# Performance work log

Hardware: AMD Instinct MI355X
Metric: run time of the kernel (lower is better)

The kernel has to match this reference:

```python
"""Hybrid chunk-causal streaming-encoder trunk: DEPTH layers of
[adaLN-modulated RMSNorm -> three parallel token mixers (forgetting attention,
multi-head latent attention, stick-breaking attention) -> per-branch projection
to D_MODEL -> per-channel sigmoid-gated merge -> output projection -> gated residual]
followed by [adaLN-modulated RMSNorm -> SwiGLU FFN -> gated residual], then a final RMSNorm.

Inputs:  x (BATCH, SEQ, D_MODEL) float32, c (BATCH, D_MODEL) float32,
         positions (BATCH, SEQ) int32 absolute frame indices, plus per-layer weights.
Output:  (BATCH, SEQ, D_MODEL).
"""
import jax, jax.numpy as jnp
from jax import lax
import numpy as np

D_MODEL = 1024
BATCH = 8
SEQ = 4096
DEPTH = 2

CHUNK = 64
Q_BLOCK = 128
EPS = 1e-6
HEAD_DIM = 64
FOX_HEADS = 8
FOX_W = FOX_HEADS * HEAD_DIM
SB_HEADS = 8
SB_W = SB_HEADS * HEAD_DIM
MLA_HEADS = 8
MLA_Q_RANK = 384
MLA_KV_RANK = 256
MLA_NOPE = 64
MLA_ROPE = 32
MLA_V = 64
MLA_W = MLA_HEADS * MLA_V
ROPE_BASE = 10000.0
N_BRANCH = 3
D_FF = -(-8 * D_MODEL // (3 * 256)) * 256

SPLIT_WIDTHS = (3 * FOX_W, FOX_HEADS, MLA_Q_RANK, MLA_KV_RANK, MLA_ROPE, 3 * SB_W, N_BRANCH * D_MODEL)
IN_WIDTH = int(sum(SPLIT_WIDTHS))
SPLIT_POINTS = [int(p) for p in np.cumsum(SPLIT_WIDTHS)[:-1]]


def rms_norm(x, g):
    xf = x.astype(jnp.float32)
    y = xf * lax.rsqrt(jnp.mean(xf * xf, axis=-1, keepdims=True) + EPS)
    return (y * g.astype(jnp.float32)).astype(x.dtype)


def rope_tables(positions, dim):
    half = dim // 2
    inv = ROPE_BASE ** (-jnp.arange(half, dtype=jnp.float32) / half)
    ang = positions.astype(jnp.float32)[..., None] * inv
    return jnp.cos(ang), jnp.sin(ang)


def apply_rope(x, cos, sin):
    x1, x2 = jnp.split(x.astype(jnp.float32), 2, axis=-1)
    out = jnp.concatenate([x1 * cos - x2 * sin, x1 * sin + x2 * cos], axis=-1)
    return out.astype(x.dtype)


def to_heads(t, n_heads):
    b, s, w = t.shape
    return t.reshape(b, s, n_heads, w // n_heads).transpose(0, 2, 1, 3)


def merge_heads(t):
    b, h, s, d = t.shape
    return t.transpose(0, 2, 1, 3).reshape(b, s, h * d)


def to_blocks(t):
    b, h, s = t.shape[:3]
    t = t.reshape((b, h, s // Q_BLOCK, Q_BLOCK) + t.shape[3:])
    return jnp.moveaxis(t, 2, 0)


def from_blocks(t):
    nb, b, h, qb = t.shape[:4]
    return jnp.moveaxis(t, 0, 2).reshape((b, h, nb * qb) + t.shape[4:])


def fox_attention(q, k, v, log_f):
    s = q.shape[2]
    scale = q.shape[-1] ** -0.5
    cum = jnp.cumsum(log_f, axis=-1)
    kpos = jnp.arange(s)
    starts = jnp.arange(s // Q_BLOCK) * Q_BLOCK

    def block(args):
        qb, fq, start = args
        qpos = start + jnp.arange(Q_BLOCK)
        logits = jnp.einsum('bhqd,bhkd->bhqk', qb, k, preferred_element_type=jnp.float32) * scale
        logits = logits + fq[..., None] - cum[..., None, :]
        logits = jnp.where(kpos[None, :] <= qpos[:, None], logits, -jnp.inf)
        p = jax.nn.softmax(logits, axis=-1)
        return jnp.einsum('bhqk,bhkd->bhqd', p.astype(v.dtype), v)

    return from_blocks(lax.map(block, (to_blocks(q), to_blocks(cum), starts)))


def mla_attention(q_nope, q_rope, k_nope, k_rope, v):
    s = q_nope.shape[2]
    scale = (MLA_NOPE + MLA_ROPE) ** -0.5
    kchunk = jnp.arange(s) // CHUNK
    starts = jnp.arange(s // Q_BLOCK) * Q_BLOCK

    def block(args):
        qn, qr, start = args
        qchunk = (start + jnp.arange(Q_BLOCK)) // CHUNK
        logits = (jnp.einsum('bhqn,bhkn->bhqk', qn, k_nope, preferred_element_type=jnp.float32)
                  + jnp.einsum('bhqr,bkr->bhqk', qr, k_rope, preferred_element_type=jnp.float32)) * scale
        logits = jnp.where(kchunk[None, :] <= qchunk[:, None], logits, -jnp.inf)
        p = jax.nn.softmax(logits, axis=-1)
        return jnp.einsum('bhqk,bhkv->bhqv', p.astype(v.dtype), v)

    return from_blocks(lax.map(block, (to_blocks(q_nope), to_blocks(q_rope), starts)))


def stick_breaking_attention(q, k, v):
    s = q.shape[2]
    scale = q.shape[-1] ** -0.5
    kpos = jnp.arange(s)
    starts = jnp.arange(s // Q_BLOCK) * Q_BLOCK

    def block(args):
        qb, start = args
        qpos = start + jnp.arange(Q_BLOCK)
        mask = kpos[None, :] < qpos[:, None]
        z = jnp.einsum('bhqd,bhkd->bhqk', qb, k, preferred_element_type=jnp.float32) * scale
        log_beta = jax.nn.log_sigmoid(z)
        log_keep = jnp.where(mask, jax.nn.log_sigmoid(-z), 0.0)
        suffix = lax.cumsum(log_keep, axis=3, reverse=True) - log_keep
        a = jnp.where(mask, jnp.exp(log_beta + suffix), 0.0)
        return jnp.einsum('bhqk,bhkd->bhqd', a.astype(v.dtype), v)

    return from_blocks(lax.map(block, (to_blocks(q), starts)))


def setup_inputs(seed: int = 0) -> dict:
    key = jax.random.key(seed)
    ks = jax.random.split(key, 24)

    def nrm(k, shape, fan_in, gain=1.0):
        return jax.random.normal(k, shape, jnp.float32) * (gain * fan_in ** -0.5)

    def gain(k, shape):
        return 1.0 + 0.1 * jax.random.normal(k, shape, jnp.float32)

    x = jax.random.normal(ks[0], (BATCH, SEQ, D_MODEL), jnp.float32)
    c = jax.random.normal(ks[1], (BATCH, D_MODEL), jnp.float32)
    offs = jax.random.randint(ks[2], (BATCH, 1), 0, 10000, dtype=jnp.int32)
    positions = jnp.arange(SEQ, dtype=jnp.int32)[None, :] + offs
    return {
        "x": x,
        "c": c,
        "positions": positions,
        "g_mix": gain(ks[3], (DEPTH, D_MODEL)),
        "w_ada": nrm(ks[4], (DEPTH, D_MODEL, 6 * D_MODEL), D_MODEL, 0.5),
        "b_ada": 0.01 * jax.random.normal(ks[5], (DEPTH, 6 * D_MODEL), jnp.float32),
        "w_in": nrm(ks[6], (DEPTH, D_MODEL, IN_WIDTH), D_MODEL),
        "b_fox_f": jax.random.uniform(ks[7], (DEPTH, FOX_HEADS), jnp.float32, 1.0, 5.0),
        "g_mla_q": gain(ks[8], (DEPTH, MLA_Q_RANK)),
        "w_mla_uq": nrm(ks[9], (DEPTH, MLA_Q_RANK, MLA_HEADS * (MLA_NOPE + MLA_ROPE)), MLA_Q_RANK),
        "g_mla_kv": gain(ks[10], (DEPTH, MLA_KV_RANK)),
        "w_mla_ukv": nrm(ks[11], (DEPTH, MLA_KV_RANK, MLA_HEADS * (MLA_NOPE + MLA_V)), MLA_KV_RANK),
        "w_o_fox": nrm(ks[12], (DEPTH, FOX_W, D_MODEL), FOX_W),
        "w_o_mla": nrm(ks[13], (DEPTH, MLA_W, D_MODEL), MLA_W),
        "w_o_sb": nrm(ks[14], (DEPTH, SB_W, D_MODEL), SB_W),
        "w_out": nrm(ks[15], (DEPTH, D_MODEL, D_MODEL), D_MODEL),
        "g_ffn": gain(ks[16], (DEPTH, D_MODEL)),
        "w_ffn_gate": nrm(ks[17], (DEPTH, D_MODEL, D_FF), D_MODEL),
        "w_ffn_up": nrm(ks[18], (DEPTH, D_MODEL, D_FF), D_MODEL),
        "w_ffn_down": nrm(ks[19], (DEPTH, D_FF, D_MODEL), D_FF),
        "g_final": gain(ks[20], (D_MODEL,)),
    }


def reference(x, c, positions, g_mix, w_ada, b_ada, w_in, b_fox_f, g_mla_q, w_mla_uq, g_mla_kv,
              w_mla_ukv, w_o_fox, w_o_mla, w_o_sb, w_out, g_ffn, w_ffn_gate, w_ffn_up, w_ffn_down,
              g_final):
    b, s, d = x.shape
    cos, sin = rope_tables(positions, MLA_ROPE)
    cond = jax.nn.silu(c)
    for l in range(DEPTH):
        mod = (cond @ w_ada[l] + b_ada[l]).reshape(b, 6, d)
        sh_a, sc_a, gt_a, sh_f, sc_f, gt_f = [mod[:, i, None, :] for i in range(6)]

        u = rms_norm(x, g_mix[l]) * (1 + sc_a) + sh_a
        proj = u @ w_in[l]
        fox_qkv, fox_f, mla_ql, mla_kvl, mla_kr, sb_qkv, gate_logit = jnp.split(proj, SPLIT_POINTS, axis=-1)

        fq, fk, fv = [to_heads(t, FOX_HEADS) for t in jnp.split(fox_qkv, 3, axis=-1)]
        log_f = jax.nn.log_sigmoid((fox_f + b_fox_f[l]).astype(jnp.float32)).transpose(0, 2, 1)
        y_fox = merge_heads(fox_attention(fq, fk, fv, log_f))

        cq = rms_norm(mla_ql, g_mla_q[l])
        q = to_heads(cq @ w_mla_uq[l], MLA_HEADS)
        q_nope = q[..., :MLA_NOPE]
        q_rope = apply_rope(q[..., MLA_NOPE:], cos[:, None], sin[:, None])
        ckv = rms_norm(mla_kvl, g_mla_kv[l])
        kv = to_heads(ckv @ w_mla_ukv[l], MLA_HEADS)
        k_nope, mla_v = kv[..., :MLA_NOPE], kv[..., MLA_NOPE:]
        k_rope = apply_rope(mla_kr, cos, sin)
        y_mla = merge_heads(mla_attention(q_nope, q_rope, k_nope, k_rope, mla_v))

        sq, sk, sv = [to_heads(t, SB_HEADS) for t in jnp.split(sb_qkv, 3, axis=-1)]
        y_sb = merge_heads(stick_breaking_attention(sq, sk, sv))

        g = jax.nn.sigmoid(gate_logit.astype(jnp.float32)).astype(x.dtype).reshape(b, s, N_BRANCH, d)
        merged = (g[:, :, 0] * (y_fox @ w_o_fox[l])
                  + g[:, :, 1] * (y_mla @ w_o_mla[l])
                  + g[:, :, 2] * (y_sb @ w_o_sb[l]))
        x = x + gt_a * (merged @ w_out[l])

        u = rms_norm(x, g_ffn[l]) * (1 + sc_f) + sh_f
        h = jax.nn.silu(u @ w_ffn_gate[l]) * (u @ w_ffn_up[l])
        x = x + gt_f * (h @ w_ffn_down[l])
    return rms_norm(x, g_final)
```

## Files before the change

kernel.hip:

```cpp
#include <hip/hip_runtime.h>
#include <hip/hip_cooperative_groups.h>
#include <cstdint>
#include <cstdio>
namespace cg = cooperative_groups;

#ifndef MEGA
#define MEGA 1
#endif

typedef unsigned short bf16_t;
typedef short bf16x8 __attribute__((ext_vector_type(8)));
typedef float f32x16 __attribute__((ext_vector_type(16)));
typedef float f32x4 __attribute__((ext_vector_type(4)));
typedef unsigned u32x2 __attribute__((ext_vector_type(2)));
#define DI __device__ __forceinline__
typedef unsigned u32x4 __attribute__((ext_vector_type(4)));
#define GLOAD16(dst, ptr) asm volatile("global_load_dwordx4 %0, %1, off" : "=v"(dst) : "v"(ptr))
#define GLOAD4(dst, ptr)  asm volatile("global_load_dword %0, %1, off" : "=v"(dst) : "v"(ptr))
#define MFMA(a, b, c) __builtin_amdgcn_mfma_f32_32x32x16_bf16((a), (b), (c), 0, 0, 0)

namespace pg8 {
#define PG8_LAS __attribute__((address_space(3)))
typedef unsigned short bf16_t;
typedef short bf16x8 __attribute__((ext_vector_type(8)));
// ... 83 lines not shown
            if (last && has_next) S.a_ready(nxt);
            if constexpr (SP2) {
            PG8_LDB(B0, 0, 0); PG8_LDB(B1, 0, 1); PG8_SCHED; PG8_LDA(At, 0, 0); PG8_STAGE(PG8_SA(1, 1), a1 + hstep, voffA);
            PG8_WAIT_V(8); PG8_WAIT_L(0); PG8_BAR; PG8_MMA(0, 0, At, B0); PG8_MMA(0, 1, At, B1); PG8_BAR; PG8_SCHED;
            PG8_LDA(At, 0, 1); PG8_STAGE(PG8_SB(0, 0), b2, voffB); PG8_STAGE(PG8_SB(0, 1), b2 + hstep, voffB); PG8_STAGE(PG8_SA(0, 0), a2, voffA);
            PG8_WAIT_V(8); PG8_WAIT_L(0); PG8_BAR; PG8_MMA(1, 0, At, B0); PG8_MMA(1, 1, At, B1); PG8_BAR; PG8_SCHED;
            PG8_LDB(B0, 1, 0); PG8_LDB(B1, 1, 1); PG8_SCHED; PG8_LDA(At, 1, 0); PG8_STAGE(PG8_SA(0, 1), a2 + hstep, voffA);
            PG8_WAIT_V(8); PG8_WAIT_L(0); PG8_BAR; PG8_MMA(0, 0, At, B0); PG8_MMA(0, 1, At, B1); PG8_BAR; PG8_SCHED;
            PG8_LDA(At, 1, 1); PG8_STAGE(PG8_SB(1, 0), b3, voffB); PG8_STAGE(PG8_SB(1, 1), b3 + hstep, voffB); PG8_STAGE(PG8_SA(1, 0), a3, voffA);
            PG8_WAIT_V(8); PG8_WAIT_L(0); PG8_BAR; PG8_MMA(1, 0, At, B0); PG8_MMA(1, 1, At, B1); PG8_BAR; PG8_SCHED;
            } else {
            PG8_LDB(B0, 0, 0); PG8_SCHED; PG8_LDA(At, 0, 0); PG8_STAGE(PG8_SA(1, 1), a1 + hstep, voffA);
            PG8_WAIT_L(8); PG8_BAR; PG8_WAIT_L(0); PG8_MMA(0, 0, At, B0); PG8_BAR; PG8_SCHED;
            PG8_LDB(B1, 0, 1); PG8_STAGE(PG8_SB(0, 0), b2, voffB);
            PG8_BAR; PG8_WAIT_L(0); PG8_MMA(0, 1, At, B1); PG8_BAR;
            PG8_LDA(At, 0, 1); PG8_STAGE(PG8_SA(0, 0), a2, voffA);
            PG8_BAR; PG8_WAIT_L(0); PG8_MMA(1, 0, At, B0); PG8_BAR; PG8_SCHED;
            PG8_STAGE(PG8_SB(0, 1), b2 + hstep, voffB);
            PG8_WAIT_V(6); PG8_BAR; PG8_MMA(1, 1, At, B1); PG8_BAR;
            PG8_LDB(B0, 1, 0); PG8_SCHED; PG8_LDA(At, 1, 0); PG8_STAGE(PG8_SA(0, 1), a2 + hstep, voffA);
            PG8_WAIT_L(8); PG8_BAR; PG8_WAIT_L(0); PG8_MMA(0, 0, At, B0); PG8_BAR; PG8_SCHED;
            PG8_LDB(B1, 1, 1); PG8_STAGE(PG8_SB(1, 0), b3, voffB);
            PG8_BAR; PG8_WAIT_L(0); PG8_MMA(0, 1, At, B1); PG8_BAR;
            PG8_LDA(At, 1, 1); PG8_STAGE(PG8_SA(1, 0), a3, voffA);
            PG8_BAR; PG8_WAIT_L(0); PG8_MMA(1, 0, At, B0); PG8_BAR; PG8_SCHED;
            PG8_STAGE(PG8_SB(1, 1), b3 + hstep, voffB);
            PG8_WAIT_V(6); PG8_BAR; PG8_MMA(1, 1, At, B1); PG8_BAR;
            }
        }
        if constexpr (ALIGN_EPI) { if (wr == 0) PG8_BAR; }
        if constexpr (!Epi::AFTER_DRAIN) { E(acc, cur, wr, wc, fr, fq); S.done(cur); }
        if (!has_next) break;
#pragma unroll
        for (int a = 0; a < 2; ++a)
#pragma unroll
            for (int b = 0; b < 2; ++b)
#pragma unroll
                for (int m = 0; m < 4; ++m)
#pragma unroll
                    for (int n = 0; n < 2; ++n) acc[a][b][m][n] = (f32x4){0.f, 0.f, 0.f, 0.f};
        cur = nxt; cA = nA; cB = nB; ++ui;
        if constexpr (ALIGN_EPI) { if (wr == 1) PG8_BAR; }
    }
    PG8_WAIT_V(0);
    if constexpr (!ALIGN_EPI) { if (wr == 0) PG8_BAR; }
    PG8_BAR;
    if constexpr (Epi::AFTER_DRAIN) { E.fused(acc, cur, wr, wc, fr, fq, lds, wid, lane); S.done(cur); }
#undef PG8_SA
#undef PG8_SB
#undef PG8_STAGE
#undef PG8_LDA
#undef PG8_LDB
#undef PG8_MMA
#undef PG8_WAIT_V
#undef PG8_WAIT_L
#undef PG8_BAR
#undef PG8_SCHED
}
}

constexpr int T_TOK = 32768;
constexpr int SEQ = 4096;
constexpr float LOG2E = 1.4426950408889634f;
constexpr float FOX_QS = 0.125f * 1.4426950408889634f;
constexpr float MLA_QS = 0.10206207261596575f * 1.4426950408889634f;
constexpr float EPS = 1e-6f;

constexpr size_t W_IN = 0, W_GATE = 4063232, W_UQ = 7208960, W_UKV = 7503872, W_OF = 7766016, W_OM = 8290304, W_OS = 8814592,
                 W_OUT = 9338880, W_FGU = 10387456, W_FD = 16154624, W_LAYER = 19038208;

constexpr int SMEM_BYTES = 2 * 74752 + 64 + 16;

struct Params {
    const float* x; const float* c; const int* pos;
    const float* g_mix; const float* w_ada; const float* b_ada; const float* w_in; const float* b_fox_f;
    const float* g_mla_q; const float* w_mla_uq; const float* g_mla_kv; const float* w_mla_ukv;
    const float* w_o_fox; const float* w_o_mla; const float* w_o_sb; const float* w_out;
    const float* g_ffn; const float* w_ffn_gate; const float* w_ffn_up; const float* w_ffn_down; const float* g_final;
    float* out;
    bf16_t* wt; float* mod; float* ropetab; float* logf; float* cum;
    bf16_t* u; bf16_t* qf; bf16_t* kf; bf16_t* vtf; bf16_t* qs; bf16_t* ks; bf16_t* vts;
    bf16_t* ql; bf16_t* kvl; bf16_t* kr; bf16_t* qn; bf16_t* qr; bf16_t* kn; bf16_t* vtm;
    bf16_t* merged; bf16_t* h;
    unsigned* bar;
};
typedef const __attribute__((address_space(4))) Params* KargPtr;
#if defined(__HIP_DEVICE_COMPILE__)
__device__ __forceinline__ KargPtr karg() { KargPtr pp = (KargPtr)__builtin_amdgcn_kernarg_segment_ptr(); asm volatile("" : "+s"(pp)); return pp; }
#else
__device__ __forceinline__ KargPtr karg() { return nullptr; }
#endif

__device__ const float ROPE_INV[16] = {1.0f, 0.5623413324356079f, 0.3162277638912201f, 0.17782793939113617f, 0.10000000149011612f, 0.05623413249850273f,
    0.03162277489900589f, 0.017782794311642647f, 0.009999999776482582f, 0.005623413249850273f, 0.003162277629598975f, 0.0017782794311642647f,
    0.0010000000474974513f, 0.000562341301701963f, 0.0003162277571391314f, 0.00017782794020604342f};

typedef __bf16 bf16x2_t __attribute__((ext_vector_type(2)));
typedef float f32x2_t __attribute__((ext_vector_type(2)));
DI unsigned pack_bf16(float lo, float hi) { const f32x2_t v = {lo, hi}; const bf16x2_t b = __builtin_convertvector(v, bf16x2_t); return __builtin_bit_cast(unsigned, b); }
DI bf16_t f2bf(float x) { return (bf16_t)(pack_bf16(x, 0.f) & 0xffffu); }
DI int vhalf() { return __builtin_amdgcn_readfirstlane((int)(threadIdx.x >> 8)); }
DI int tidx() { int t = threadIdx.x & 255; asm volatile("" : "+v"(t)); return t; }
DI int bidx() { int t = __builtin_amdgcn_readfirstlane((int)(blockIdx.x * 2 + (threadIdx.x >> 8))); asm volatile("" : "+s"(t)); return t; }
DI int gdim() { int t = gridDim.x * 2; asm volatile("" : "+s"(t)); return t; }
constexpr int VSMEM = 74752;
constexpr int FLAGS_OFF = 2 * VSMEM;
DI float fexp2(float x) { return __builtin_amdgcn_exp2f(x); }
DI float flog2(float x) { return __builtin_amdgcn_logf(x); }
DI float frcp(float x) { return __builtin_amdgcn_rcpf(x); }
DI float sigmoidf_(float x) { return frcp(1.0f + fexp2(-x * LOG2E)); }

DI bool next_tile(int it, int MT, int NT, int& mt, int& nt) {
    const int perx = gdim() >> 3, xcd = bidx() & 7, slot = bidx() >> 3;
    const long L = ((long)it * 8 + xcd) * perx + slot;
    if (L >= (long)MT * NT) return false;
    const int gsz = 8 * NT; const int grp = (int)(L / gsz), wi = (int)(L % gsz);
    mt = grp * 8 + (wi & 7); nt = wi >> 3; return true;
}

template <int BK>
DI void gemm_mainloop(const bf16_t* A, int lda, const bf16_t* B, int ldb, int K, f32x16 (&acc)[2][2], unsigned char* smem) {
    constexpr int CPR = BK / 8;
    constexpr int RPP = 256 / CPR;
    constexpr int NJ = 128 / RPP;
    constexpr int ROWB = BK * 2 + 16;
    constexpr int OPB = 128 * ROWB;
    constexpr int STB = 2 * OPB;
    constexpr int PASSB = RPP * ROWB;
    const int tid = tidx(), lane = tid & 63, w = tid >> 6, wm = w >> 1, wn = w & 1, r = lane & 31, hh = lane >> 5;
    const int lrow = tid / CPR, lcol = (tid % CPR) * 8;
    const bf16_t* ap = A + (size_t)lrow * lda + lcol;
    const bf16_t* bp = B + (size_t)lrow * ldb + lcol;
    const size_t astep = (size_t)RPP * lda, bstep = (size_t)RPP * ldb;
    const int st_off = lrow * ROWB + (tid % CPR) * 16;
    u32x4 ra0, ra1, ra2, ra3, rb0, rb1, rb2, rb3;
    ra0 = *(const u32x4*)(ap); rb0 = *(const u32x4*)(bp);
    ra1 = *(const u32x4*)(ap + astep); rb1 = *(const u32x4*)(bp + bstep);
    if constexpr (NJ == 4) { ra2 = *(const u32x4*)(ap + 2 * astep); rb2 = *(const u32x4*)(bp + 2 * bstep); ra3 = *(const u32x4*)(ap + 3 * astep); rb3 = *(const u32x4*)(bp + 3 * bstep); }
    else { ra2 = ra0; ra3 = ra0; rb2 = rb0; rb3 = rb0; }
#define GEMM_STAGE(D_) do { unsigned char* d_ = (D_); \
        *(u32x4*)(d_) = ra0; *(u32x4*)(d_ + OPB) = rb0; *(u32x4*)(d_ + PASSB) = ra1; *(u32x4*)(d_ + OPB + PASSB) = rb1; \
        if constexpr (NJ == 4) { *(u32x4*)(d_ + 2 * PASSB) = ra2; *(u32x4*)(d_ + OPB + 2 * PASSB) = rb2; *(u32x4*)(d_ + 3 * PASSB) = ra3; *(u32x4*)(d_ + OPB + 3 * PASSB) = rb3; } } while (0)
    GEMM_STAGE(smem + st_off);
    __syncthreads();
    const int nk = K / BK;
    const int rdA = (wm * 64 + r) * ROWB + hh * 16;
    const int rdB = OPB + (wn * 64 + r) * ROWB + hh * 16;
#define GEMM_FRAGS(KS_, A0_, A1_, B0_, B1_) do { \
        A0_ = *(const bf16x8*)(sa + (KS_) * 32); A1_ = *(const bf16x8*)(sa + 32 * ROWB + (KS_) * 32); \
        B0_ = *(const bf16x8*)(sb + (KS_) * 32); B1_ = *(const bf16x8*)(sb + 32 * ROWB + (KS_) * 32); } while (0)
#define GEMM_MFMA4(A0_, A1_, B0_, B1_) do { \
        acc[0][0] = MFMA(A0_, B0_, acc[0][0]); acc[0][1] = MFMA(A0_, B1_, acc[0][1]); \
        acc[1][0] = MFMA(A1_, B0_, acc[1][0]); acc[1][1] = MFMA(A1_, B1_, acc[1][1]); } while (0)
#define GEMM_COMPUTE(BUF_) do { \
        const unsigned char* sa = smem + (BUF_) * STB + rdA; \
        const unsigned char* sb = smem + (BUF_) * STB + rdB; \
        bf16x8 fa0, fa1, fb0, fb1, ga0, ga1, gb0, gb1; \
        GEMM_FRAGS(0, fa0, fa1, fb0, fb1); \
        GEMM_FRAGS(1, ga0, ga1, gb0, gb1); \
        __builtin_amdgcn_sched_barrier(0); \
        GEMM_MFMA4(fa0, fa1, fb0, fb1); \
        if constexpr (BK == 64) { \
            __builtin_amdgcn_sched_barrier(0); \
            GEMM_FRAGS(2, fa0, fa1, fb0, fb1); \
            __builtin_amdgcn_sched_barrier(0); \
            GEMM_MFMA4(ga0, ga1, gb0, gb1); \
            __builtin_amdgcn_sched_barrier(0); \
// ... 541 lines not shown
        const int K = isq ? 384 : 256;
        const bf16_t* A = (isq ? p->ql : p->kvl) + (size_t)m0 * K;
        __syncthreads();
        {
            const int row = tid >> 1, half = tid & 1; const int hk = K >> 1;
            const uint4* ar = (const uint4*)(A + (size_t)row * K + half * hk);
            float ss = 0.f;
#pragma unroll 8
            for (int j = 0; j < (hk >> 3); ++j) {
                const uint4 v = ar[j];
                const unsigned uu[4] = {v.x, v.y, v.z, v.w};
#pragma unroll
                for (int e = 0; e < 4; ++e) { const float lo = __uint_as_float(uu[e] << 16), hi = __uint_as_float(uu[e] & 0xffff0000u); ss += lo * lo + hi * hi; }
            }
            ss += __shfl_xor(ss, 1);
            if (half == 0) rs[row] = rsqrtf(ss / (float)K + EPS);
        }
        __syncthreads();
        f32x16 acc[2][2]; zero_acc(acc);
        if (isq) {
            const bf16_t* Bw = WQ + (size_t)nt * 128 * 384;
            if (nt < 4) {
                gemm_mainloop<64>(Bw, 384, A, 384, 384, acc, smem);
                scale_acc_q(acc, rs, MLA_QS);
                stage_store_128(acc, p->qn + (size_t)m0 * 512 + nt * 128, 512, smem);
            } else {
                gemm_mainloop<64>(A, 384, Bw, 384, 384, acc, smem);
                const int tt = nt - 4; const int head = tt * 4 + wn * 2 + (r >> 4), ii = r & 15;
                const float* __restrict__ rt = p->ropetab; bf16_t* __restrict__ qrp = p->qr;
#pragma unroll
                for (int mi = 0; mi < 2; ++mi) {
                    const int rbase = wm * 64 + mi * 32 + 4 * hh;
                    f32x2_t cs[16];
#pragma unroll
                    for (int i = 0; i < 16; ++i) cs[i] = *(const f32x2_t*)(rt + 2 * ((m0 + rbase + 8 * (i >> 2) + (i & 3)) * 16 + ii));
#pragma unroll
                    for (int i = 0; i < 16; ++i) {
                        const int row = rbase + 8 * (i >> 2) + (i & 3);
                        const int t = m0 + row; const float sc = rs[row] * MLA_QS;
                        const float x1 = acc[mi][0][i] * sc, x2 = acc[mi][1][i] * sc;
                        qrp[t * 256 + head * 32 + ii] = f2bf(x1 * cs[i][0] - x2 * cs[i][1]);
                        qrp[t * 256 + head * 32 + 16 + ii] = f2bf(x1 * cs[i][1] + x2 * cs[i][0]);
                    }
                }
                __syncthreads(); __syncthreads();
            }
        } else {
            const int n2 = nt - 6;
            const bf16_t* Bw = WKV + (size_t)n2 * 128 * 256;
            if (n2 < 4) {
                gemm_mainloop<64>(Bw, 256, A, 256, 256, acc, smem);
                scale_acc_q(acc, rs, 1.0f);
                stage_store_128(acc, p->kn + (size_t)m0 * 512 + n2 * 128, 512, smem);
            } else {
                gemm_mainloop<64>(A, 256, Bw, 256, 256, acc, smem);
                scale_acc_p(acc, rs);
                stage_store_vt(acc, p->vtm, b, (n2 - 4) * 128, s0, smem);
            }
        }
    }
    __syncthreads();
    float* fs = (float*)smem;
    for (int bh = bidx(); bh < 64; bh += gdim()) {
        const f32x4* src = (const f32x4*)(p->logf + (size_t)bh * SEQ + tid * 16);
        f32x4 v[4];
        float run = 0.f;
#pragma unroll
        for (int j = 0; j < 4; ++j) { v[j] = src[j];
#pragma unroll
            for (int e = 0; e < 4; ++e) { run += v[j][e]; v[j][e] = run; } }
        float incl = run;
#pragma unroll
        for (int o = 1; o < 64; o <<= 1) { const float tv = __shfl_up(incl, o); if (lane >= o) incl += tv; }
        if (lane == 63) fs[w] = incl;
        __syncthreads();
        float pre = incl - run;
        for (int ww = 0; ww < w; ++ww) pre += fs[ww];
        f32x4* dst = (f32x4*)(p->cum + (size_t)bh * SEQ + tid * 16);
#pragma unroll
        for (int j = 0; j < 4; ++j) { f32x4 o;
#pragma unroll
            for (int e = 0; e < 4; ++e) o[e] = v[j][e] + pre; dst[j] = o; }
        __syncthreads();
    }
}

template <int TYPE>
DI void attn_item(KargPtr p, int b, int h, int qb, unsigned char* smem) {
    constexpr int DK = (TYPE == 1) ? 96 : (TYPE == 0 ? 80 : 64), KS = DK / 16, KROWB = (DK + 8) * 2, VROWB = 144;
    constexpr int KBYTES = 64 * KROWB, VBYTES = 64 * VROWB, BUFB = KBYTES + VBYTES + 256;
    const int tid = tidx(), lane = tid & 63, w = tid >> 6, r = lane & 31, hh = lane >> 5;
    const int q0 = qb * 128, qw = q0 + 32 * w, myq = qw + r;
    const size_t tokq = (size_t)b * SEQ + myq;
    unsigned* flags = (unsigned*)(smem - vhalf() * VSMEM + FLAGS_OFF);
    const int w8 = vhalf() * 4 + w;

    bf16x8 qfrag[KS];
    if (TYPE == 1) {
#pragma unroll
        for (int ks = 0; ks < 4; ++ks) qfrag[ks] = *(const bf16x8*)(p->qn + tokq * 512 + h * 64 + ks * 16 + hh * 8);
#pragma unroll
        for (int ks = 4; ks < KS; ++ks) qfrag[ks] = *(const bf16x8*)(p->qr + tokq * 256 + h * 32 + (ks - 4) * 16 + hh * 8);
    } else {
        const bf16_t* qg = (TYPE == 0 ? p->qf : p->qs) + tokq * 512 + h * 64;
#pragma unroll
        for (int ks = 0; ks < 4; ++ks) qfrag[ks] = *(const bf16x8*)(qg + ks * 16 + hh * 8);
        if (TYPE == 0) { const u32x4 one3 = hh == 0 ? (u32x4){0x3F803F80u, 0x00003F80u, 0u, 0u} : (u32x4){0u, 0u, 0u, 0u}; qfrag[KS - 1] = __builtin_bit_cast(bf16x8, one3); }
    }
    const bf16_t* Kg = (TYPE == 0 ? p->kf : TYPE == 1 ? p->kn : p->ks) + (size_t)b * SEQ * 512 + h * 64;
    const bf16_t* Vg = (TYPE == 0 ? p->vtf : TYPE == 1 ? p->vtm : p->vts) + (size_t)(b * 8 + h) * 64 * SEQ;
    const bf16_t* Krg = p->kr + (size_t)b * SEQ * 32;
    const float* cumg = p->cum + (size_t)(b * 8 + h) * SEQ;

    const int ntiles = 2 * qb + 2;
    u32x4 rk0A, rk1A, rv0A, rv1A, rkrA, rk0B, rk1B, rv0B, rv1B, rkrB; float rckA = 0.f, rckB = 0.f;
    rkrA = (u32x4){0u, 0u, 0u, 0u}; rkrB = rkrA;
    const int ldrow = tid >> 3, ldch = tid & 7;
    const int vpos = 16 * (ldch >> 1) + 4 * (ldch & 1);
#define LOAD_TILE(S, KT_) do { \
        const int k0_ = (KT_) * 64; \
        GLOAD16(rk0##S, Kg + (size_t)(k0_ + ldrow) * 512 + ldch * 8); \
        GLOAD16(rk1##S, Kg + (size_t)(k0_ + 32 + ldrow) * 512 + ldch * 8); \
        GLOAD16(rv0##S, Vg + (size_t)k0_ * 64 + ldrow * 64 + ldch * 8); \
        GLOAD16(rv1##S, Vg + (size_t)k0_ * 64 + (32 + ldrow) * 64 + ldch * 8); \
        if (TYPE == 1) GLOAD16(rkr##S, Krg + (size_t)(k0_ + (tid >> 2)) * 32 + (tid & 3) * 8); \
        if (TYPE == 0) GLOAD4(rck##S, cumg + k0_ + (tid & 63)); \
    } while (0)
#define WAIT_ALL(S) asm volatile("s_waitcnt vmcnt(0)" : "+v"(rk0##S), "+v"(rk1##S), "+v"(rv0##S), "+v"(rv1##S), "+v"(rkr##S), "+v"(rck##S))
#define WAIT_OLD(S) do { if (TYPE == 2) asm volatile("s_waitcnt vmcnt(4)" : "+v"(rk0##S), "+v"(rk1##S), "+v"(rv0##S), "+v"(rv1##S), "+v"(rkr##S), "+v"(rck##S)); \
        else asm volatile("s_waitcnt vmcnt(5)" : "+v"(rk0##S), "+v"(rk1##S), "+v"(rv0##S), "+v"(rv1##S), "+v"(rkr##S), "+v"(rck##S)); } while (0)
#define STORE_TILE(S, BUF_) do { \
        unsigned char* kb_ = smem + (BUF_) * BUFB; unsigned char* vb_ = kb_ + KBYTES; \
        *(u32x4*)(kb_ + ldrow * KROWB + ldch * 16) = rk0##S; \
        *(u32x4*)(kb_ + (32 + ldrow) * KROWB + ldch * 16) = rk1##S; \
        { u32x2 lo, hi; lo.x = rv0##S.x; lo.y = rv0##S.y; hi.x = rv0##S.z; hi.y = rv0##S.w; \
          *(u32x2*)(vb_ + ldrow * VROWB + vpos * 2) = lo; *(u32x2*)(vb_ + ldrow * VROWB + (vpos + 8) * 2) = hi; } \
        { u32x2 lo, hi; lo.x = rv1##S.x; lo.y = rv1##S.y; hi.x = rv1##S.z; hi.y = rv1##S.w; \
          *(u32x2*)(vb_ + (32 + ldrow) * VROWB + vpos * 2) = lo; *(u32x2*)(vb_ + (32 + ldrow) * VROWB + (vpos + 8) * 2) = hi; } \
        if (TYPE == 1) *(u32x4*)(kb_ + (tid >> 2) * KROWB + 128 + (tid & 3) * 16) = rkr##S; \
        if (TYPE == 0) { if (tid < 64) { \
            const float c_ = -rck##S * LOG2E; \
            const unsigned h_ = pack_bf16(c_, 0.f) & 0xffffu; const float r1_ = c_ - __uint_as_float(h_ << 16); \
            const unsigned m_ = pack_bf16(r1_, 0.f) & 0xffffu; const float r2_ = r1_ - __uint_as_float(m_ << 16); \
            const unsigned l_ = pack_bf16(r2_, 0.f) & 0xffffu; \
            *(u32x4*)(kb_ + tid * KROWB + 128) = (u32x4){h_ | (m_ << 16), l_, 0u, 0u}; \
            *(u32x4*)(kb_ + tid * KROWB + 144) = (u32x4){0u, 0u, 0u, 0u}; } } \
    } while (0)
#define TILE_OF(J_) ((TYPE == 2) ? (ntiles - 1 - ((J_) < ntiles ? (J_) : ntiles - 1)) : ((J_) < ntiles ? (J_) : ntiles - 1))

    f32x16 o0, o1;
#pragma unroll
    for (int i = 0; i < 16; ++i) { o0[i] = 0.f; o1[i] = 0.f; }
    float m = -1e30f, lsum = 0.f, carry = 0.f;
    bool wdone = false;

    auto compute = [&](const int kt, const int buf) __attribute__((always_inline)) {
        const unsigned char* kb = smem + buf * BUFB; const unsigned char* vb = kb + KBYTES;
        const int k0 = kt * 64;
        bool need;
        if (TYPE == 0) need = (k0 <= qw + 31);
        else if (TYPE == 1) need = (k0 <= qw);
        else need = (k0 <= qw + 30) && !wdone;
        if (need) {
            f32x16 s0, s1;
#pragma unroll
            for (int i = 0; i < 16; ++i) { s0[i] = 0.f; s1[i] = 0.f; }
#pragma unroll
            for (int ks = 0; ks < KS; ++ks) {
                const bf16x8 a0 = *(const bf16x8*)(kb + r * KROWB + ks * 32 + hh * 16);
                const bf16x8 a1 = *(const bf16x8*)(kb + (32 + r) * KROWB + ks * 32 + hh * 16);
                s0 = MFMA(a0, qfrag[ks], s0); s1 = MFMA(a1, qfrag[ks], s1);
            }
            if (TYPE != 2) {
                if (TYPE == 0) {
                    if (k0 + 63 > qw) {
                        asm volatile("");
                        const int rel = myq - k0 - 4 * hh;
#pragma unroll
                        for (int i = 0; i < 16; ++i) {
                            const int off = 8 * (i >> 2) + (i & 3);
                            if (off > rel) s0[i] = -1e30f;
                            if (off + 32 > rel) s1[i] = -1e30f;
                        }
                    }
                }
                float mx = s0[0];
#pragma unroll
                for (int i = 1; i < 16; ++i) mx = fmaxf(mx, s0[i]);
#pragma unroll
                for (int i = 0; i < 16; ++i) mx = fmaxf(mx, s1[i]);
                mx = fmaxf(mx, __shfl_xor(mx, 32));
                const float mnew = fmaxf(m, mx);
                const float alpha = fexp2(m - mnew);
                m = mnew;
                float ps = 0.f;
#pragma unroll
                for (int i = 0; i < 16; ++i) { s0[i] = fexp2(s0[i] - mnew); s1[i] = fexp2(s1[i] - mnew); ps += s0[i] + s1[i]; }
                lsum = lsum * alpha + ps;
#pragma unroll
                for (int i = 0; i < 16; ++i) { o0[i] *= alpha; o1[i] *= alpha; }
            } else {
                float lk0[16], lk1[16];
#pragma unroll
                for (int i = 0; i < 16; ++i) {
                    {
                        const float z = s0[i]; const float sp = flog2(1.0f + fexp2(-fabsf(z)));
                        const float lb = fminf(z, 0.f) - sp;
                        s0[i] = lb; lk0[i] = lb - z;
                    }
                    {
                        const float z = s1[i]; const float sp = flog2(1.0f + fexp2(-fabsf(z)));
                        const float lb = fminf(z, 0.f) - sp;
                        s1[i] = lb; lk1[i] = lb - z;
                    }
                }
                if (k0 + 63 >= qw) {
                    asm volatile("");
                    const int rel = myq - k0 - 4 * hh;
#pragma unroll
                    for (int i = 0; i < 16; ++i) {
                        const int off = 8 * (i >> 2) + (i & 3);
                        if (off >= rel) { lk0[i] = 0.f; s0[i] = -1e30f; }
                        if (off + 32 >= rel) { lk1[i] = 0.f; s1[i] = -1e30f; }
                    }
                }
                float run = carry;
#pragma unroll
                for (int g = 3; g >= 0; --g) {
                    const float G = (lk1[4 * g] + lk1[4 * g + 1]) + (lk1[4 * g + 2] + lk1[4 * g + 3]);
                    const float Gp = __shfl_xor(G, 32);
                    const float base = run + (hh == 0 ? Gp : 0.f);
                    const float e3 = base, e2 = e3 + lk1[4 * g + 3], e1 = e2 + lk1[4 * g + 2], e0 = e1 + lk1[4 * g + 1];
                    s1[4 * g + 3] = fexp2(s1[4 * g + 3] + e3); s1[4 * g + 2] = fexp2(s1[4 * g + 2] + e2);
                    s1[4 * g + 1] = fexp2(s1[4 * g + 1] + e1); s1[4 * g] = fexp2(s1[4 * g] + e0);
                    run += G + Gp;
                }
#pragma unroll
                for (int g = 3; g >= 0; --g) {
                    const float G = (lk0[4 * g] + lk0[4 * g + 1]) + (lk0[4 * g + 2] + lk0[4 * g + 3]);
                    const float Gp = __shfl_xor(G, 32);
                    const float base = run + (hh == 0 ? Gp : 0.f);
                    const float e3 = base, e2 = e3 + lk0[4 * g + 3], e1 = e2 + lk0[4 * g + 2], e0 = e1 + lk0[4 * g + 1];
                    s0[4 * g + 3] = fexp2(s0[4 * g + 3] + e3); s0[4 * g + 2] = fexp2(s0[4 * g + 2] + e2);
                    s0[4 * g + 1] = fexp2(s0[4 * g + 1] + e1); s0[4 * g] = fexp2(s0[4 * g] + e0);
                    run += G + Gp;
                }
                carry = run;
            }
#pragma unroll
            for (int s2 = 0; s2 < 2; ++s2) {
                unsigned pk0[4], pk1[4];
#pragma unroll
                for (int j = 0; j < 4; ++j) { pk0[j] = pack_bf16(s0[8 * s2 + 2 * j], s0[8 * s2 + 2 * j + 1]); pk1[j] = pack_bf16(s1[8 * s2 + 2 * j], s1[8 * s2 + 2 * j + 1]); }
                const uint4 u0 = make_uint4(pk0[0], pk0[1], pk0[2], pk0[3]), u1 = make_uint4(pk1[0], pk1[1], pk1[2], pk1[3]);
                const bf16x8 pf0 = __builtin_bit_cast(bf16x8, u0), pf1 = __builtin_bit_cast(bf16x8, u1);
                const bf16x8 v00 = *(const bf16x8*)(vb + r * VROWB + (16 * s2 + 8 * hh) * 2);
                const bf16x8 v01 = *(const bf16x8*)(vb + (32 + r) * VROWB + (16 * s2 + 8 * hh) * 2);
                const bf16x8 v10 = *(const bf16x8*)(vb + r * VROWB + (32 + 16 * s2 + 8 * hh) * 2);
                const bf16x8 v11 = *(const bf16x8*)(vb + (32 + r) * VROWB + (32 + 16 * s2 + 8 * hh) * 2);
                o0 = MFMA(v00, pf0, o0); o1 = MFMA(v01, pf0, o1);
                o0 = MFMA(v10, pf1, o0); o1 = MFMA(v11, pf1, o1);
            }
        }
    };
#define SB_FLAGS(N_) do { if (TYPE == 2) { wdone = (__all(carry < -170.f) != 0); if (lane == 0) flags[((N_) & 1) * 8 + w8] = wdone ? 1u : 0u; } } while (0)
#define SB_DONE(N_) (TYPE == 2 && ((flags[((N_) & 1) * 8] & flags[((N_) & 1) * 8 + 1] & flags[((N_) & 1) * 8 + 2] & flags[((N_) & 1) * 8 + 3] & flags[((N_) & 1) * 8 + 4] & flags[((N_) & 1) * 8 + 5] & flags[((N_) & 1) * 8 + 6] & flags[((N_) & 1) * 8 + 7]) != 0u))
    __syncthreads();
    if (TYPE == 2 && tid < 16) flags[tid] = 0;
    LOAD_TILE(A, TILE_OF(0));
    WAIT_ALL(A);
    STORE_TILE(A, 0);
    LOAD_TILE(A, TILE_OF(1));
    __syncthreads();
    for (int n = 0; n < ntiles; n += 2) {
        LOAD_TILE(B, TILE_OF(n + 2));
        __builtin_amdgcn_sched_barrier(0);
        compute(TILE_OF(n), 0);
        __builtin_amdgcn_sched_barrier(0);
        WAIT_OLD(A);
        STORE_TILE(A, 1);
        SB_FLAGS(n);
        __syncthreads();
        if (SB_DONE(n)) break;
        if (n + 1 >= ntiles) break;
        LOAD_TILE(A, TILE_OF(n + 3));
        __builtin_amdgcn_sched_barrier(0);
        compute(TILE_OF(n + 1), 1);
        __builtin_amdgcn_sched_barrier(0);
        WAIT_OLD(B);
        STORE_TILE(B, 0);
        SB_FLAGS(n + 1);
        __syncthreads();
        if (SB_DONE(n + 1)) break;
    }
    asm volatile("s_waitcnt vmcnt(0)" : "+v"(rk0A), "+v"(rk1A), "+v"(rv0A), "+v"(rv1A), "+v"(rkrA), "+v"(rckA), "+v"(rk0B), "+v"(rk1B), "+v"(rv0B), "+v"(rv1B), "+v"(rkrB), "+v"(rckB));
    float inv = 1.0f;
    if (TYPE != 2) { const float lt = lsum + __shfl_xor(lsum, 32); inv = frcp(lt); }
    bf16_t* yg = (TYPE == 0 ? p->qf : TYPE == 1 ? p->qn : p->qs) + tokq * 512 + h * 64;
#pragma unroll
    for (int g = 0; g < 4; ++g) {
        u32x2 a, c2;
        a.x = pack_bf16(o0[4 * g] * inv, o0[4 * g + 1] * inv); a.y = pack_bf16(o0[4 * g + 2] * inv, o0[4 * g + 3] * inv);
        c2.x = pack_bf16(o1[4 * g] * inv, o1[4 * g + 1] * inv); c2.y = pack_bf16(o1[4 * g + 2] * inv, o1[4 * g + 3] * inv);
        *(u32x2*)(yg + 8 * g + 4 * hh) = a;
        *(u32x2*)(yg + 32 + 8 * g + 4 * hh) = c2;
    }
}

DI void phase_attn(KargPtr p, unsigned char* smem) {
    for (int idx = bidx(); idx < 6144; idx += gdim()) {
        if (idx < 4096) {
            const int j = idx >> 9, g = (idx >> 7) & 3, rem = idx & 127, bh = rem & 63;
            const int qb = 31 - 4 * j - ((j & 1) ? 3 - g : g);
            const int type = ((rem >> 6) + j) & 1;
            if (type == 0) attn_item<0>(p, bh >> 3, bh & 7, qb, smem);
            else attn_item<1>(p, bh >> 3, bh & 7, qb, smem);
        } else {
            const int j = idx - 4096; const int qb = 31 - (j >> 6), bh = j & 63;
            attn_item<2>(p, bh >> 3, bh & 7, qb, smem);
        }
    }
}

DI void phase_merge(KargPtr p, int l, unsigned char* smem) {
    const bf16_t* WL = p->wt + (size_t)l * W_LAYER;
    unsigned* park = (unsigned*)(smem + 40960) + tidx();
    for (int it = 0;; ++it) {
        int mt, nt; if (!next_tile(it, 256, 8, mt, nt)) break;
        const int m0 = mt * 128;
        f32x16 mer[2][2]; zero_acc(mer);
#pragma unroll 1
        for (int br = 0; br < 3; ++br) {
            f32x16 acc[2][2]; zero_acc(acc);
            gemm_mainloop<32>(WL + W_GATE + (size_t)(br * 1024 + nt * 128) * 1024, 1024, p->u + (size_t)m0 * 1024, 1024, 1024, acc, smem);
#pragma unroll
            for (int a = 0; a < 2; ++a)
#pragma unroll
                for (int c = 0; c < 2; ++c)
#pragma unroll
                    for (int j = 0; j < 8; ++j) park[((a * 2 + c) * 8 + j) * 256] = pack_bf16(sigmoidf_(acc[a][c][2 * j]), sigmoidf_(acc[a][c][2 * j + 1]));
            zero_acc(acc);
            const bf16_t* Y = (br == 0 ? p->qf : br == 1 ? p->qn : p->qs) + (size_t)m0 * 512;
            const bf16_t* WO = WL + (br == 0 ? W_OF : br == 1 ? W_OM : W_OS) + (size_t)nt * 128 * 512;
            gemm_mainloop<32>(WO, 512, Y, 512, 512, acc, smem);
#pragma unroll
            for (int a = 0; a < 2; ++a)
#pragma unroll
                for (int c = 0; c < 2; ++c)
#pragma unroll
                    for (int j = 0; j < 8; ++j) {
                        const unsigned gv = park[((a * 2 + c) * 8 + j) * 256];
                        const float g0 = __uint_as_float(gv << 16), g1 = __uint_as_float(gv & 0xffff0000u);
                        mer[a][c][2 * j] += g0 * acc[a][c][2 * j]; mer[a][c][2 * j + 1] += g1 * acc[a][c][2 * j + 1];
                    }
        }
        stage_store_128(mer, p->merged + (size_t)m0 * 1024 + nt * 128, 1024, smem);
    }
}

DI void phase_outproj(KargPtr p, int l, unsigned char* smem_phys) {
    EpiResidual E; E.xin = (l == 0) ? p->x : p->out; E.xout = p->out; E.modl = p->mod + (size_t)l * 8 * 6144; E.gidx = 2;
    big_gemm(p->merged, p->wt + (size_t)l * W_LAYER + W_OUT, 1024, 1024, E, smem_phys);
}
DI void phase_ffn_up(KargPtr p, int l, unsigned char* smem_phys) {
    EpiFfnUp E; E.h = p->h;
    big_gemm(p->u, p->wt + (size_t)l * W_LAYER + W_FGU, 5632, 1024, E, smem_phys);
}
DI void phase_ffn_down(KargPtr p, int l, unsigned char* smem_phys) {
    EpiResidual E; E.xin = p->out; E.xout = p->out; E.modl = p->mod + (size_t)l * 8 * 6144; E.gidx = 5;
    big_gemm(p->h, p->wt + (size_t)l * W_LAYER + W_FD, 1024, 2816, E, smem_phys);
}

DI void run_phase(int ph, int l, unsigned char* smem_phys) {
#ifdef ONLY_PH
    if (ph != ONLY_PH) return;
#endif
    KargPtr p = karg();
    unsigned char* smem = smem_phys + vhalf() * VSMEM;
    switch (ph) {
    case 0: phase_prep(p, smem); break;
    case 1: phase_norm((l == 0) ? p->x : p->out, p->g_mix + l * 1024, p->mod + (size_t)l * 8 * 6144, 0, 1, p->u); break;
    case 2: phase_inproj(p, l, smem_phys); break;
    case 3: phase_mla_up(p, l, smem); break;
    case 4: phase_attn(p, smem); break;
    case 5: phase_merge(p, l, smem); break;
    case 6: phase_outproj(p, l, smem_phys); break;
    case 7: phase_norm(p->out, p->g_ffn + l * 1024, p->mod + (size_t)l * 8 * 6144, 3, 4, p->u); break;
    case 8: phase_ffn_up(p, l, smem_phys); break;
    case 9: phase_ffn_down(p, l, smem_phys); break;
    default: phase_final(p); break;
    }
}

#define XB_TMO      128
#define XB_XCNT(j)  (256  + 64 * (j))
// ... 18 lines not shown
DI void xcd_barrier_complete(unsigned* bar, unsigned x, unsigned& nloc, unsigned& nx) {
    const unsigned G = gridDim.x * gridDim.y * gridDim.z;
    unsigned sum, cnt, mine, sp = 0u;
    for (;;) {
        sum = 0u; cnt = 0u; mine = 0u;
#pragma unroll
        for (unsigned j = 0; j < 16; ++j) { const unsigned c = xb_ld(&bar[XB_XCNT(j)]); sum += c; cnt += (c > 0u) ? 1u : 0u; mine = (j == x) ? c : mine; }
        if (sum == G) break;
        __builtin_amdgcn_s_sleep(1);
        if ((++sp & 255u) == 0u) { if (xb_ld(&bar[XB_TMO])) break; if (sp > XB_SPIN_CAP) { atomicAdd(&bar[XB_TMO], 1u); break; } }
    }
    nloc = mine > 0u ? mine : 1u; nx = cnt > 0u ? cnt : 1u;
}
DI void xcd_barrier(const XcdBarrier& b) {
    asm volatile("s_waitcnt vmcnt(0)" ::: "memory");
    __syncthreads();
    if (threadIdx.x == 0) {
        unsigned* bar = b.bar;
        __builtin_amdgcn_s_waitcnt(0);
        unsigned nloc = b.st[0], nx = b.st[1];
        if (nloc == 0u) { xcd_barrier_complete(bar, b.x, nloc, nx); b.st[0] = nloc; b.st[1] = nx; }
        const unsigned old = xb_add(&bar[XB_XSUB(b.x)], 1u);
        const unsigned gen = old / nloc;
        if (old + 1u == (gen + 1u) * nloc) {
            __builtin_amdgcn_fence(__ATOMIC_RELEASE, "agent");
            asm volatile("s_waitcnt vmcnt(0)" ::: "memory");
            const unsigned og = xb_add(&bar[XB_TOP], 1u);
            const unsigned tg = og / nx;
            if (og + 1u == (tg + 1u) * nx) xb_add(&bar[XB_TOPGEN], 1u);
            else XB_SPIN(xb_ld(&bar[XB_TOPGEN]) == tg, bar);
            __builtin_amdgcn_fence(__ATOMIC_ACQUIRE, "agent");
            xb_add(&bar[XB_XGEN(b.x)], 1u);
            asm volatile("s_waitcnt vmcnt(0)" ::: "memory");
        } else {
            XB_SPIN(xb_ld(&bar[XB_XGEN(b.x)]) == gen, bar);
            __builtin_amdgcn_fence(__ATOMIC_ACQUIRE, "agent");
            asm volatile("s_waitcnt vmcnt(0)" ::: "memory");
        }
    }
    __syncthreads();
}

#if MEGA
__global__ void __launch_bounds__(512, 2) __attribute__((amdgpu_waves_per_eu(2, 2))) mega_kernel(Params p) {
    extern __shared__ __attribute__((aligned(16))) unsigned char smem[];
    cg::grid_group grid = cg::this_grid();
    volatile LAS unsigned* st = (volatile LAS unsigned*)(smem + SMEM_BYTES - 16);
    if (threadIdx.x == 0) { st[0] = 0u; st[1] = 0u; }
    __syncthreads();
    const XcdBarrier xb = xcd_barrier_post(karg()->bar, st);
    run_phase(0, 0, smem);
    grid.sync();
#pragma unroll 1
    for (int l = 0; l < 2; ++l) {
#pragma unroll 1
        for (int ph = 1; ph <= 9; ++ph) {
            run_phase(ph, l, smem); xcd_barrier(xb);
#ifdef DBL_PH
            if (ph == DBL_PH) { run_phase(ph, l, smem); xcd_barrier(xb); }
#endif
        }
    }
    run_phase(10, 0, smem);
}
#else
__global__ void __launch_bounds__(512, 2) __attribute__((amdgpu_waves_per_eu(2, 2))) phase_kernel(Params p, int ph, int l) {
    extern __shared__ __attribute__((aligned(16))) unsigned char smem[];
    run_phase(ph, l, smem);
}
#endif

extern "C" void kernel_launch(void* const* d_in, const int* in_sizes, int n_in, void* d_out, int out_size, void* d_ws, size_t ws_size, hipStream_t stream) {
    (void)in_sizes; (void)n_in; (void)out_size;
    Params p{};
    p.x = (const float*)d_in[0]; p.c = (const float*)d_in[1]; p.pos = (const int*)d_in[2];
    p.g_mix = (const float*)d_in[3]; p.w_ada = (const float*)d_in[4]; p.b_ada = (const float*)d_in[5]; p.w_in = (const float*)d_in[6]; p.b_fox_f = (const float*)d_in[7];
    p.g_mla_q = (const float*)d_in[8]; p.w_mla_uq = (const float*)d_in[9]; p.g_mla_kv = (const float*)d_in[10]; p.w_mla_ukv = (const float*)d_in[11];
    p.w_o_fox = (const float*)d_in[12]; p.w_o_mla = (const float*)d_in[13]; p.w_o_sb = (const float*)d_in[14]; p.w_out = (const float*)d_in[15];
    p.g_ffn = (const float*)d_in[16]; p.w_ffn_gate = (const float*)d_in[17]; p.w_ffn_up = (const float*)d_in[18]; p.w_ffn_down = (const float*)d_in[19]; p.g_final = (const float*)d_in[20];
    p.out = (float*)d_out;
    unsigned char* ws = (unsigned char*)d_ws; size_t off = 0;
    auto take = [&](size_t bytes) { unsigned char* q = ws + off; off += (bytes + 255) & ~(size_t)255; return q; };
    p.bar = (unsigned*)take(16384);
    p.wt = (bf16_t*)take(2 * W_LAYER * 2);
    p.mod = (float*)take(2 * 8 * 6144 * 4);
    p.ropetab = (float*)take((size_t)T_TOK * 16 * 2 * 4);
    p.logf = (float*)take((size_t)64 * SEQ * 4);
    p.cum = (float*)take((size_t)64 * SEQ * 4);
    p.u = (bf16_t*)take((size_t)T_TOK * 1024 * 2);
    p.qf = (bf16_t*)take((size_t)T_TOK * 512 * 2);
    p.kf = (bf16_t*)take((size_t)T_TOK * 512 * 2);
    p.vtf = (bf16_t*)take((size_t)T_TOK * 512 * 2);
    p.qs = (bf16_t*)take((size_t)T_TOK * 512 * 2);
    p.ks = (bf16_t*)take((size_t)T_TOK * 512 * 2);
    p.vts = (bf16_t*)take((size_t)T_TOK * 512 * 2);
    p.ql = (bf16_t*)take((size_t)T_TOK * 384 * 2);
    p.kvl = (bf16_t*)take((size_t)T_TOK * 256 * 2);
    p.kr = (bf16_t*)take((size_t)T_TOK * 32 * 2);
    p.qn = (bf16_t*)take((size_t)T_TOK * 512 * 2);
    p.qr = (bf16_t*)take((size_t)T_TOK * 256 * 2);
    p.kn = (bf16_t*)take((size_t)T_TOK * 512 * 2);
    p.vtm = (bf16_t*)take((size_t)T_TOK * 512 * 2);
    p.merged = p.kf;
    p.h = p.qf;
    if (off > ws_size) { fprintf(stderr, "kernel_launch: workspace too small: need %zu, have %zu\n", off, ws_size); return; }

#if MEGA
    static int grid_blocks = 0;
    if (!grid_blocks) {
        int dev = 0, cus = 0, per_cu = 0;
        (void)hipGetDevice(&dev);
        (void)hipDeviceGetAttribute(&cus, hipDeviceAttributeMultiprocessorCount, dev);
        (void)hipFuncSetAttribute((const void*)mega_kernel, hipFuncAttributeMaxDynamicSharedMemorySize, SMEM_BYTES);
        (void)hipOccupancyMaxActiveBlocksPerMultiprocessor(&per_cu, (const void*)mega_kernel, 512, SMEM_BYTES);
        per_cu = 1;
        grid_blocks = cus * per_cu;
        grid_blocks &= ~7;
    }
    (void)hipMemsetAsync(p.bar, 0, 16384, stream);
    void* args[] = {&p};
    hipError_t e = hipLaunchCooperativeKernel((const void*)mega_kernel, dim3(grid_blocks), dim3(512), args, SMEM_BYTES, stream);
    if (e != hipSuccess) fprintf(stderr, "cooperative launch failed: %s (grid %d)\n", hipGetErrorString(e), grid_blocks);
#else
    static bool attr = false;
    if (!attr) { (void)hipFuncSetAttribute((const void*)phase_kernel, hipFuncAttributeMaxDynamicSharedMemorySize, SMEM_BYTES); attr = true; }
    const int G = 512;
    hipLaunchKernelGGL(phase_kernel, dim3(G), dim3(256), SMEM_BYTES, stream, p, 0, 0);
    for (int l = 0; l < 2; ++l)
        for (int ph = 1; ph <= 9; ++ph) hipLaunchKernelGGL(phase_kernel, dim3(G), dim3(256), SMEM_BYTES, stream, p, ph, l);
    hipLaunchKernelGGL(phase_kernel, dim3(G), dim3(256), SMEM_BYTES, stream, p, 10, 0);
#endif
}
```

Measured before the change: 5.153 ms.

## Skip negligible forgetting-attention key tiles via norm-bound early exit

Adds a per-(batch,head) max key-norm computed during the cumulative log-forget scan. Forgetting-attention tiles are now processed newest-first, and each wave stops once a Cauchy-Schwarz bound on the score plus the tile's cumulative decay falls far below the running max. It also rotates head assignment across query-block groups for load balance. This removes work on distant keys whose weights are near zero, at the cost of an extra pass over K and a bound that only approximates exact masking.

```diff
diff --git a/kernel.hip b/kernel.hip
--- a/kernel.hip
+++ b/kernel.hip
@@ -189,7 +189,7 @@
     bf16_t* u; bf16_t* qf; bf16_t* kf; bf16_t* vtf; bf16_t* qs; bf16_t* ks; bf16_t* vts;
     bf16_t* ql; bf16_t* kvl; bf16_t* kr; bf16_t* qn; bf16_t* qr; bf16_t* kn; bf16_t* vtm;
     bf16_t* merged; bf16_t* h;
-    unsigned* bar;
+    unsigned* bar; float* kmax;
 };
 typedef const __attribute__((address_space(4))) Params* KargPtr;
 #if defined(__HIP_DEVICE_COMPILE__)
@@ -897,6 +897,28 @@
 #pragma unroll
             for (int e = 0; e < 4; ++e) o[e] = v[j][e] + pre; dst[j] = o; }
         __syncthreads();
+        {
+            const bf16_t* kp = p->kf + (size_t)(bh >> 3) * SEQ * 512 + (bh & 7) * 64 + (size_t)tid * 16 * 512;
+            float mx = 0.f;
+            for (int rr = 0; rr < 16; ++rr) {
+                const uint4* q4 = (const uint4*)(kp + (size_t)rr * 512);
+                uint4 vv[8];
+#pragma unroll
+                for (int c = 0; c < 8; ++c) vv[c] = q4[c];
+                float ss = 0.f;
+#pragma unroll
+                for (int c = 0; c < 8; ++c) { const unsigned uu[4] = {vv[c].x, vv[c].y, vv[c].z, vv[c].w};
+#pragma unroll
+                    for (int e = 0; e < 4; ++e) { const float lo = __uint_as_float(uu[e] << 16), hi = __uint_as_float(uu[e] & 0xffff0000u); ss += lo * lo + hi * hi; } }
+                mx = fmaxf(mx, ss);
+            }
+#pragma unroll
+            for (int o = 32; o >= 1; o >>= 1) mx = fmaxf(mx, __shfl_xor(mx, o));
+            if (lane == 0) fs[16 + w] = mx;
+            __syncthreads();
+            if (tid == 0) p->kmax[bh] = sqrtf(fmaxf(fmaxf(fs[16], fs[17]), fmaxf(fs[18], fs[19]))) * 1.01f;
+            __syncthreads();
+        }
     }
 }
 
@@ -959,21 +981,35 @@
             const unsigned m_ = pack_bf16(r1_, 0.f) & 0xffffu; const float r2_ = r1_ - __uint_as_float(m_ << 16); \
             const unsigned l_ = pack_bf16(r2_, 0.f) & 0xffffu; \
             *(u32x4*)(kb_ + tid * KROWB + 128) = (u32x4){h_ | (m_ << 16), l_, 0u, 0u}; \
-            *(u32x4*)(kb_ + tid * KROWB + 144) = (u32x4){0u, 0u, 0u, 0u}; } } \
+            *(u32x4*)(kb_ + tid * KROWB + 144) = (u32x4){0u, 0u, 0u, 0u}; \
+            if (tid == 63) *(float*)(vb_ + VBYTES) = c_; } } \
     } while (0)
-#define TILE_OF(J_) ((TYPE == 2) ? (ntiles - 1 - ((J_) < ntiles ? (J_) : ntiles - 1)) : ((J_) < ntiles ? (J_) : ntiles - 1))
+#define TILE_OF(J_) ((TYPE != 1) ? (ntiles - 1 - ((J_) < ntiles ? (J_) : ntiles - 1)) : ((J_) < ntiles ? (J_) : ntiles - 1))
 
     f32x16 o0, o1;
 #pragma unroll
     for (int i = 0; i < 16; ++i) { o0[i] = 0.f; o1[i] = 0.f; }
     float m = -1e30f, lsum = 0.f, carry = 0.f;
     bool wdone = false;
+    float qbound = 0.f;
+    if (TYPE == 0) {
+        float ss = 0.f;
+#pragma unroll
+        for (int ks = 0; ks < 4; ++ks) { const u32x4 qq = __builtin_bit_cast(u32x4, qfrag[ks]);
+#pragma unroll
+            for (int e = 0; e < 4; ++e) { const float lo = __uint_as_float(qq[e] << 16), hi = __uint_as_float(qq[e] & 0xffff0000u); ss += lo * lo + hi * hi; } }
+        ss += __shfl_xor(ss, 32);
+        qbound = sqrtf(ss) * 1.01f * p->kmax[b * 8 + h];
+    }
 
     auto compute = [&](const int kt, const int buf) __attribute__((always_inline)) {
         const unsigned char* kb = smem + buf * BUFB; const unsigned char* vb = kb + KBYTES;
         const int k0 = kt * 64;
         bool need;
-        if (TYPE == 0) need = (k0 <= qw + 31);
+        if (TYPE == 0) {
+            if (!wdone && k0 <= qw + 31) wdone = (__all(qbound + *(const float*)(vb + VBYTES) - m < -150.f) != 0);
+            need = (k0 <= qw + 31) && !wdone;
+        }
         else if (TYPE == 1) need = (k0 <= qw);
         else need = (k0 <= qw + 30) && !wdone;
         if (need) {
@@ -1078,10 +1114,10 @@
             }
         }
     };
-#define SB_FLAGS(N_) do { if (TYPE == 2) { wdone = (__all(carry < -170.f) != 0); if (lane == 0) flags[((N_) & 1) * 8 + w8] = wdone ? 1u : 0u; } } while (0)
-#define SB_DONE(N_) (TYPE == 2 && ((flags[((N_) & 1) * 8] & flags[((N_) & 1) * 8 + 1] & flags[((N_) & 1) * 8 + 2] & flags[((N_) & 1) * 8 + 3] & flags[((N_) & 1) * 8 + 4] & flags[((N_) & 1) * 8 + 5] & flags[((N_) & 1) * 8 + 6] & flags[((N_) & 1) * 8 + 7]) != 0u))
-    __syncthreads();
-    if (TYPE == 2 && tid < 16) flags[tid] = 0;
+#define SB_FLAGS(N_) do { if (TYPE != 1) { if (TYPE == 2) wdone = (__all(carry < -170.f) != 0); if (lane == 0) flags[((N_) & 1) * 8 + w8] = wdone ? 1u : 0u; } } while (0)
+#define SB_DONE(N_) (TYPE != 1 && ((flags[((N_) & 1) * 8] & flags[((N_) & 1) * 8 + 1] & flags[((N_) & 1) * 8 + 2] & flags[((N_) & 1) * 8 + 3] & flags[((N_) & 1) * 8 + 4] & flags[((N_) & 1) * 8 + 5] & flags[((N_) & 1) * 8 + 6] & flags[((N_) & 1) * 8 + 7]) != 0u))
+    __syncthreads();
+    if (TYPE != 1 && tid < 16) flags[tid] = 0;
     LOAD_TILE(A, TILE_OF(0));
     WAIT_ALL(A);
     STORE_TILE(A, 0);
@@ -1125,7 +1161,7 @@
 DI void phase_attn(KargPtr p, unsigned char* smem) {
     for (int idx = bidx(); idx < 6144; idx += gdim()) {
         if (idx < 4096) {
-            const int j = idx >> 9, g = (idx >> 7) & 3, rem = idx & 127, bh = rem & 63;
+            const int j = idx >> 9, g = (idx >> 7) & 3, rem = idx & 127, bh = ((rem & 63) + 13 * j) & 63;
             const int qb = 31 - 4 * j - ((j & 1) ? 3 - g : g);
             const int type = ((rem >> 6) + j) & 1;
             if (type == 0) attn_item<0>(p, bh >> 3, bh & 7, qb, smem);
@@ -1310,6 +1346,7 @@
     unsigned char* ws = (unsigned char*)d_ws; size_t off = 0;
     auto take = [&](size_t bytes) { unsigned char* q = ws + off; off += (bytes + 255) & ~(size_t)255; return q; };
     p.bar = (unsigned*)take(16384);
+    p.kmax = (float*)take(256);
     p.wt = (bf16_t*)take(2 * W_LAYER * 2);
     p.mod = (float*)take(2 * 8 * 6144 * 4);
     p.ropetab = (float*)take((size_t)T_TOK * 16 * 2 * 4);
```

Result: faster. 5.047 ms (-2.1%).
